# Optimization experiments

Measured on AMD Instinct MI355X. Metric: run time of the kernel, lower is better.

The kernel has to match this reference:

```python
"""Hybrid parallel-branch diffusion backbone: DEPTH layers over latent tokens with a context prefix.

Inputs:
  x      (BATCH, SEQ, D_MODEL)      noisy latent tokens on a flattened grid (row = t // GRID_W, col = t % GRID_W)
  c      (BATCH, D_MODEL)           per-sample conditioning vector (timestep + pooled condition)
  ctx    (BATCH, CTX_LEN, D_MODEL)  context tokens (no grid, no position)
  c_ctx  (D_MODEL,)                 learned constant conditioning vector for context tokens
  per-layer parameters stacked along a leading DEPTH axis.
Output:
  (BATCH, SEQ, D_MODEL) latent stream after the final RMSNorm.

Each layer: adaLN-modulated RMSNorm -> one combined input projection whose columns feed four parallel
mixers (GQA attention with qk-RMSNorm and 2-D axial rotary, short gated conv, grouped 2-D Fourier
mixing, multi-scale centred pooling) plus four per-channel sigmoid branch gates -> per-branch
projections to D_MODEL -> gated sum -> one output projection -> adaLN gate + residual; then an
adaLN-modulated ConvFFN (gated MLP with centred depthwise width-3 conv) + residual. Context tokens go
through the same weights, modulated by c_ctx, and only read context; latent queries attend to latent
plus all context keys in one softmax.
"""
import jax, jax.numpy as jnp
from jax import lax

D_MODEL = 1024
BATCH = 8
SEQ = 2048
DEPTH = 2

CTX_LEN = 256
GRID_W = 64
NORM_EPS = 1e-6

N_HEADS = 8
N_KV_HEADS = 2
HEAD_DIM = 64
Q_GROUP = N_HEADS // N_KV_HEADS
Q_WIDTH = N_HEADS * HEAD_DIM
KV_WIDTH = N_KV_HEADS * HEAD_DIM
ROPE_THETA = 10000.0
AXIS_PAIRS = HEAD_DIM // 4
Q_BLOCK = 128

SC_WIDTH = 256
FOURIER_GROUPS = 4
FOURIER_WIDTH = 256
FOURIER_GROUP = FOURIER_WIDTH // FOURIER_GROUPS
POOL_WINDOWS = (2, 4, 8, 16)
POOL_WIDTH = 256
POOL_GROUP = POOL_WIDTH // len(POOL_WINDOWS)

N_BRANCHES = 4
D_FF = 2816

OFF_Q = 0
OFF_K = OFF_Q + Q_WIDTH
OFF_V = OFF_K + KV_WIDTH
OFF_SC = OFF_V + KV_WIDTH
OFF_F = OFF_SC + 3 * SC_WIDTH
OFF_P = OFF_F + FOURIER_WIDTH
OFF_G = OFF_P + POOL_WIDTH
IN_WIDTH = OFF_G + N_BRANCHES * D_MODEL


def rmsnorm(x, g):
    xf = x.astype(jnp.float32)
    y = xf * lax.rsqrt(jnp.mean(xf * xf, axis=-1, keepdims=True) + NORM_EPS)
    return (y * g.astype(jnp.float32)).astype(x.dtype)


def adaln(cvec, w_mod, b_mod):
    m = jax.nn.silu(cvec) @ w_mod + b_mod
    return m.reshape(cvec.shape[0], 6, D_MODEL)


def modulate(h, shift, scale):
    return h * (1.0 + scale[:, None, :]) + shift[:, None, :]


def dwconv3(x, w):
    xp = jnp.pad(x, ((0, 0), (1, 1), (0, 0)))
    return xp[:, :-2] * w[0] + xp[:, 1:-1] * w[1] + xp[:, 2:] * w[2]


def axial_rope(n):
    rows = n // GRID_W
    row = jnp.repeat(jnp.arange(rows), GRID_W).astype(jnp.float32)
    col = jnp.tile(jnp.arange(GRID_W), rows).astype(jnp.float32)
    inv = ROPE_THETA ** (-jnp.arange(AXIS_PAIRS, dtype=jnp.float32) / AXIS_PAIRS)
    ang = jnp.stack([row[:, None] * inv, col[:, None] * inv], axis=1)
    ang = ang[None, :, None, :, None, :]
    return jnp.cos(ang), jnp.sin(ang)


def apply_rope(x, cos, sin):
    b, n, h, _ = x.shape
    xr = x.astype(jnp.float32).reshape(b, n, h, 2, 2, AXIS_PAIRS)
    rot = jnp.concatenate([-xr[..., 1:2, :], xr[..., 0:1, :]], axis=-2)
    return (xr * cos + rot * sin).reshape(b, n, h, HEAD_DIM).astype(x.dtype)


def kv_heads(z_kv, k_gain):
    b, n, _ = z_kv.shape
    k = rmsnorm(z_kv[..., :KV_WIDTH].reshape(b, n, N_KV_HEADS, HEAD_DIM), k_gain)
    v = z_kv[..., KV_WIDTH:].reshape(b, n, N_KV_HEADS, HEAD_DIM)
    return k, v


def attend_blocked(q, k, v):
    b, n, _, _ = q.shape
    nb = n // Q_BLOCK
    qb = q.reshape(b, nb, Q_BLOCK, N_KV_HEADS, Q_GROUP, HEAD_DIM).transpose(1, 0, 2, 3, 4, 5)
    scale = HEAD_DIM ** -0.5

    def one_block(qq):
        s = jnp.einsum("bqkgd,bskd->bkgqs", qq, k).astype(jnp.float32) * scale
        p = jax.nn.softmax(s, axis=-1).astype(v.dtype)
        return jnp.einsum("bkgqs,bskd->bqkgd", p, v)

    o = lax.map(one_block, qb)
    return o.transpose(1, 0, 2, 3, 4, 5).reshape(b, n, Q_WIDTH)


def pool_minus_identity(x):
    _, n, _ = x.shape
    xf = x.astype(jnp.float32)
    cs = jnp.pad(jnp.cumsum(xf, axis=1), ((0, 0), (1, 0), (0, 0)))
    t = jnp.arange(n)
    outs = []
    for gi, w in enumerate(POOL_WINDOWS):
        left, right = (w - 1) // 2, w // 2
        lo = jnp.maximum(t - left, 0)
        hi = jnp.minimum(t + right + 1, n)
        sl = slice(gi * POOL_GROUP, (gi + 1) * POOL_GROUP)
        csg = cs[..., sl]
        cnt = (hi - lo).astype(jnp.float32)[None, :, None]
        mean = (jnp.take(csg, hi, axis=1) - jnp.take(csg, lo, axis=1)) / cnt
        outs.append(mean - xf[..., sl])
    return jnp.concatenate(outs, axis=-1).astype(x.dtype)


def token_mixers(z, k, v, q_gain, conv_sc, pool_mat, pool_scale,
                 w_br_attn, w_br_sc, w_br_f, w_br_p, w_out, rope, ctx_kv):
    b, n, _ = z.shape
    q = rmsnorm(z[..., OFF_Q:OFF_K].reshape(b, n, N_HEADS, HEAD_DIM), q_gain)
    if rope is not None:
        cos, sin = rope
        q = apply_rope(q, cos, sin)
        k = apply_rope(k, cos, sin)
    if ctx_kv is not None:
        k = jnp.concatenate([k, ctx_kv[0]], axis=1)
        v = jnp.concatenate([v, ctx_kv[1]], axis=1)
    o_attn = attend_blocked(q, k, v) @ w_br_attn
    zs = z[..., OFF_SC:OFF_F]
    gb, gc, xs = zs[..., :SC_WIDTH], zs[..., SC_WIDTH:2 * SC_WIDTH], zs[..., 2 * SC_WIDTH:]
    o_sc = (gb * dwconv3(gc * xs, conv_sc)) @ w_br_sc
    xg = z[..., OFF_F:OFF_P].astype(jnp.float32).reshape(b, n, FOURIER_GROUPS, FOURIER_GROUP)
    xfour = jnp.fft.fft2(xg, axes=(1, 3), norm="ortho").real.astype(z.dtype).reshape(b, n, FOURIER_WIDTH)
    o_f = xfour @ w_br_f
    pooled = pool_minus_identity(z[..., OFF_P:OFF_G]).reshape(b, n, len(POOL_WINDOWS), POOL_GROUP)
    yp = jnp.einsum("bngc,gcd->bngd", pooled, pool_mat).reshape(b, n, POOL_WIDTH) * pool_scale
    o_p = yp @ w_br_p
    g = jax.nn.sigmoid(z[..., OFF_G:].reshape(b, n, N_BRANCHES, D_MODEL))
    y = g[:, :, 0] * o_attn + g[:, :, 1] * o_sc + g[:, :, 2] * o_f + g[:, :, 3] * o_p
    return y @ w_out


def conv_ffn(h, w_up, conv_w, w_down):
    u = dwconv3(h @ w_up, conv_w)
    a, bval = u[..., :D_FF], u[..., D_FF:]
    return (jax.nn.silu(a) * bval) @ w_down


def setup_inputs(seed: int = 0) -> dict:
    key = jax.random.key(seed)
    ks = jax.random.split(key, 24)
    f32 = jnp.float32

    def nrm(k, shape, scale):
        return jax.random.normal(k, shape, f32) * scale

    L, D = DEPTH, D_MODEL
    return {
        "x": nrm(ks[0], (BATCH, SEQ, D), 1.0),
        "c": nrm(ks[1], (BATCH, D), 1.0),
        "ctx": nrm(ks[2], (BATCH, CTX_LEN, D), 1.0),
        "c_ctx": nrm(ks[3], (D,), 1.0),
        "w_mod": nrm(ks[4], (L, D, 6 * D), 0.5 * D ** -0.5),
        "b_mod": nrm(ks[5], (L, 6 * D), 0.02),
        "norm1": 1.0 + nrm(ks[6], (L, D), 0.02),
        "norm2": 1.0 + nrm(ks[7], (L, D), 0.02),
        "w_in": nrm(ks[8], (L, D, IN_WIDTH), D ** -0.5),
        "conv_sc": nrm(ks[9], (L, 3, SC_WIDTH), 3 ** -0.5),
        "qk_gain": 1.0 + nrm(ks[10], (L, 2, HEAD_DIM), 0.02),
        "pool_mat": nrm(ks[11], (L, len(POOL_WINDOWS), POOL_GROUP, POOL_GROUP), POOL_GROUP ** -0.5),
        "pool_scale": 1.0 + nrm(ks[12], (L, POOL_WIDTH), 0.02),
        "w_br_attn": nrm(ks[13], (L, Q_WIDTH, D), Q_WIDTH ** -0.5),
        "w_br_sc": nrm(ks[14], (L, SC_WIDTH, D), SC_WIDTH ** -0.5),
        "w_br_f": nrm(ks[15], (L, FOURIER_WIDTH, D), FOURIER_WIDTH ** -0.5),
        "w_br_p": nrm(ks[16], (L, POOL_WIDTH, D), POOL_WIDTH ** -0.5),
        "w_out": nrm(ks[17], (L, D, D), D ** -0.5),
        "w_up": nrm(ks[18], (L, D, 2 * D_FF), D ** -0.5),
        "w_conv_ffn": nrm(ks[19], (L, 3, 2 * D_FF), 3 ** -0.5),
        "w_down": nrm(ks[20], (L, D_FF, D), D_FF ** -0.5),
        "final_norm": 1.0 + nrm(ks[21], (D,), 0.02),
    }


def reference(x, c, ctx, c_ctx, w_mod, b_mod, norm1, norm2, w_in, conv_sc, qk_gain, pool_mat,
              pool_scale, w_br_attn, w_br_sc, w_br_f, w_br_p, w_out, w_up, w_conv_ffn, w_down, final_norm):
    rope = axial_rope(x.shape[1])
    lat, cx = x, ctx
    for l in range(DEPTH):
        m_lat = adaln(c, w_mod[l], b_mod[l])
        m_ctx = adaln(c_ctx[None], w_mod[l], b_mod[l])
        q_gain, k_gain = qk_gain[l, 0], qk_gain[l, 1]
        mixer_params = (q_gain, conv_sc[l], pool_mat[l], pool_scale[l],
                        w_br_attn[l], w_br_sc[l], w_br_f[l], w_br_p[l], w_out[l])
        last = l == DEPTH - 1

        hc = modulate(rmsnorm(cx, norm1[l]), m_ctx[:, 0], m_ctx[:, 1])
        if last:
            kc, vc = kv_heads(hc @ w_in[l][:, OFF_K:OFF_SC], k_gain)
        else:
            zc = hc @ w_in[l]
            kc, vc = kv_heads(zc[..., OFF_K:OFF_SC], k_gain)

        hl = modulate(rmsnorm(lat, norm1[l]), m_lat[:, 0], m_lat[:, 1])
        zl = hl @ w_in[l]
        kl, vl = kv_heads(zl[..., OFF_K:OFF_SC], k_gain)
        lat = lat + m_lat[:, 2][:, None, :] * token_mixers(zl, kl, vl, *mixer_params, rope, (kc, vc))
        hf = modulate(rmsnorm(lat, norm2[l]), m_lat[:, 3], m_lat[:, 4])
        lat = lat + m_lat[:, 5][:, None, :] * conv_ffn(hf, w_up[l], w_conv_ffn[l], w_down[l])

        if not last:
            cx = cx + m_ctx[:, 2][:, None, :] * token_mixers(zc, kc, vc, *mixer_params, None, None)
            hfc = modulate(rmsnorm(cx, norm2[l]), m_ctx[:, 3], m_ctx[:, 4])
            cx = cx + m_ctx[:, 5][:, None, :] * conv_ffn(hfc, w_up[l], w_conv_ffn[l], w_down[l])
    return rmsnorm(lat, final_norm)
```

## Files before the change

kernel.hip:

```cpp
#include <hip/hip_runtime.h>
#include <hip/hip_cooperative_groups.h>
#include <cstdio>
#include <cstdint>
namespace cg = cooperative_groups;

#define LAS __attribute__((address_space(3)))
#define DI __device__ __forceinline__
typedef unsigned short bf16_t;
typedef short bf16x8 __attribute__((ext_vector_type(8)));
typedef short s16x4 __attribute__((ext_vector_type(4)));
typedef float f32x4 __attribute__((ext_vector_type(4)));
typedef float f32x2_t __attribute__((ext_vector_type(2)));
typedef float f32x16 __attribute__((ext_vector_type(16)));
typedef unsigned u32x4 __attribute__((ext_vector_type(4)));
typedef unsigned u32x2 __attribute__((ext_vector_type(2)));
typedef __bf16 bf16x2_t __attribute__((ext_vector_type(2)));

constexpr int D = 1024, SEQ = 2048, NB = 8, CTXL = 256;
constexpr int ML = NB * SEQ;
constexpr int MC = NB * CTXL;
constexpr int MT = ML + MC;
constexpr int INW = 6144, DFF = 2816, UPW = 5632;
constexpr int NZ = 6400;
constexpr int SKV = SEQ + CTXL;
constexpr float EPS = 1e-6f;

constexpr size_t MiB = 1u << 20;
constexpr size_t WS_CTL = 0;
constexpr size_t WS_MODS = 64 * 1024;
constexpr size_t MODS_BYTES = 2 * 9 * 6144 * 4;
constexpr size_t WS_ROPE = 1 * MiB;
constexpr size_t WS_CX = 2 * MiB;
constexpr size_t WS_FML = 10 * MiB;
constexpr size_t WS_FMC = 26 * MiB;
constexpr size_t WS_WIN = 27 * MiB;
constexpr size_t WS_WBR = WS_WIN + (size_t)NZ * 1024 * 2;
constexpr size_t WS_WOUT = 42 * MiB;
constexpr size_t WS_H = 44 * MiB;
constexpr size_t WS_ACT4 = 44 * MiB;
constexpr size_t WS_ZQ = 89 * MiB;
constexpr size_t WS_ZS = 107 * MiB;
constexpr size_t WS_ZP = 134 * MiB;
constexpr size_t WS_KB = 143 * MiB;
constexpr size_t WS_VT = WS_KB + (size_t)NB * 2 * SKV * 64 * 2;
constexpr size_t WS_YTL = 152 * MiB;
constexpr size_t WS_YTC = 168 * MiB;
constexpr size_t WS_G8 = 170 * MiB;
constexpr size_t WS_PY = 134 * MiB;
constexpr size_t WS_Y = 89 * MiB;
constexpr size_t WS_ACT = 89 * MiB;
constexpr size_t WS_WUP = 226 * MiB;
constexpr size_t WS_WDN = 237 * MiB;
constexpr size_t WS_RAW = 243 * MiB;
constexpr size_t WS_END = 256 * MiB;
static_assert(WS_WBR + 1024 * 1280 * 2 <= WS_WOUT && WS_VT + (size_t)NB * 2 * SKV * 64 * 2 <= WS_YTL, "ws map");
static_assert(WS_G8 + (size_t)MT * 4096 <= WS_WDN + 6 * MiB && WS_RAW + 288ull * 4 * UPW * 2 <= WS_END, "ws map");
static_assert(WS_ACT + (size_t)MT * DFF * 2 <= WS_WUP, "ws map");

constexpr int LDS_BYTES = 131072 + 4096;

DI unsigned cvtpk(float lo, float hi) { f32x2_t v = {lo, hi}; bf16x2_t b = __builtin_convertvector(v, bf16x2_t); return __builtin_bit_cast(unsigned, b); }
DI float bflo(unsigned u) { return __uint_as_float(u << 16); }
DI float bfhi(unsigned u) { return __uint_as_float(u & 0xffff0000u); }
DI float wave_sum(float v) {
#pragma unroll
    for (int o = 1; o < 64; o <<= 1) v += __shfl_xor(v, o);
    return v;
}
DI int tid_() { int t; asm volatile("v_mov_b32 %0, %1" : "=v"(t) : "v"((int)threadIdx.x)); return t; }
DI float sigmoidf_(float v) { return 1.0f / (1.0f + __expf(-v)); }

struct Params { const float* in[22]; float* out; unsigned char* ws; };
typedef const __attribute__((address_space(4))) Params* KP;
DI KP getp() { KP q = (KP)__builtin_amdgcn_kernarg_segment_ptr(); asm volatile("" : "+s"(q)); return q; }

namespace pg8 {
constexpr int BM = 256, BK = 64, HALF = 128, HTB = HALF * BK * 2, STAGE_BYTES = 8 * HTB, NXCD = 8, WGM = 8;
DI int lds_byte(int r, int c) { const int st = (r >> 4) * 2 + (c >> 5), rr = r & 15, cc = c & 31, ob = rr * 64 + cc * 2; return st * 1024 + (ob ^ (((ob >> 9) & 1) << 5)); }
DI void stage_rc(int b, int& R, int& C) { const int st = b / 1024, sb = b % 1024, swz = sb ^ (((sb >> 9) & 1) << 5); R = (st >> 1) * 16 + swz / 64; C = (st & 1) * 32 + (swz % 64) / 2; }
DI int perm32(int rho) { const int n = rho >> 4, i = rho & 15; return 8 * (i >> 2) + 4 * n + (i & 3); }

struct Unit { int pm, pn, koff, nt, tag; };
struct Gemm { const bf16_t* A; const bf16_t* Bt; int lda, ldb; };

struct Sched {
    int nM, nN, nwg, G, c, nx, xpm0, xpn, sub, nt;
    DI void init(int nM_, int nN_, int G_, int c_, int nt_) { nM = nM_; nN = nN_; nwg = nM * nN; G = G_; c = c_; nx = 0; xpm0 = 0; xpn = 0; sub = 1; nt = nt_; }
    DI bool next(int i, Unit& u) const {
        int ti = i, s = 0;
        if (sub == 4) { ti = i >> 2; s = i & 3; }
        const long L = (long)ti * G + c;
        if (L < nwg) {
            int wgid = (int)L; { const int q = nwg / NXCD, r = nwg % NXCD, xcd = wgid % NXCD, off = wgid / NXCD; wgid = (xcd < r ? xcd * (q + 1) : r * (q + 1) + (xcd - r) * q) + off; }
            const int nig = WGM * nN, gid = wgid / nig, fm = gid * WGM, gsz = (nM - fm) < WGM ? (nM - fm) : WGM;
            u.pm = fm + ((wgid % nig) % gsz); u.pn = (wgid % nig) / gsz;
        } else if (L - nwg < nx) { u.pm = xpm0 + (int)(L - nwg); u.pn = xpn; }
        else return false;
        if (sub == 4) { u.tag = s; u.koff = (s == 0) ? 0 : 256 + 256 * s; u.nt = (s == 0) ? 8 : 4; }
        else { u.tag = 0; u.koff = 0; u.nt = nt; }
        return true;
    }
};

typedef f32x4 Acc[2][2][4][2];
DI void zero_acc(Acc& acc) {
#pragma unroll
    for (int a = 0; a < 2; ++a)
#pragma unroll
        for (int b = 0; b < 2; ++b)
#pragma unroll
            for (int m = 0; m < 4; ++m)
#pragma unroll
// ... 392 lines not shown
    const float* pm = q->in[11] + (size_t)l * 4 * 64 * 64; const float* psc = q->in[12] + (size_t)l * 256; const float* wp = q->in[16] + (size_t)l * 256 * D;
    for (int e = gt; e < 256 * 1024; e += NGT) {
        const int n = e & 1023, gc = e >> 10, g = gc >> 6;
        float a = 0.f;
#pragma unroll 8
        for (int d = 0; d < 64; ++d) a += pm[(size_t)gc * 64 + d] * psc[g * 64 + d] * wp[(size_t)(g * 64 + d) * D + n];
        WbrT[(size_t)n * 1280 + 1024 + gc] = (bf16_t)(cvtpk(a, 0.f) & 0xffff);
    }
    __syncthreads();
}

DI void conv_ffn(int l, LAS unsigned char* lds, int G) {
    KP q = getp(); unsigned char* ws = q->ws;
    const int tid = tid_(), lane = tid & 63, wave = tid >> 6;
    const int gw = blockIdx.x * 8 + wave, NGW = G * 8;
    LAS float* scr = (LAS float*)(lds + wave * 8448);
    bf16_t* WupT = (bf16_t*)(ws + WS_WUP); bf16_t* WdnT = (bf16_t*)(ws + WS_WDN);
    constexpr int I_U = 16 * 176, I_D = 44 * 32;
    for (int it = gw; it < I_U + I_D; it += NGW) {
        int r = it;
        if (r < I_U) { const int kb = r / 176, nb = r % 176, n0 = nb * 32; transpose_item(q->in[18] + (size_t)l * D * UPW, UPW, kb * 64, n0, WupT, wup_dest(n0), 1024, 0, scr, lane); continue; } r -= I_U;
        { const int kb = r / 32, nb = r % 32; transpose_item(q->in[20] + (size_t)l * DFF * D, D, kb * 64, nb * 32, WdnT, nb * 32, DFF, 0, scr, lane); }
    }
}

DI void norm_row(const float* xrow, const float* gain, const float* shift, const float* scale, bf16_t* orow, int lane) {
    const f32x4* xr = (const f32x4*)xrow + lane;
    f32x4 v[4]; float s = 0.f;
#pragma unroll
    for (int j = 0; j < 4; ++j) { v[j] = xr[64 * j]; s += (v[j][0] * v[j][0] + v[j][1] * v[j][1]) + (v[j][2] * v[j][2] + v[j][3] * v[j][3]); }
    const float rstd = rsqrtf(wave_sum(s) * (1.0f / D) + EPS);
#pragma unroll
    for (int j = 0; j < 4; ++j) {
        const int c = 256 * j + 4 * lane;
        const f32x4 g = *(const f32x4*)(gain + c), sh = *(const f32x4*)(shift + c), sc = *(const f32x4*)(scale + c);
        const f32x4 y = (v[j] * rstd) * g;
        const f32x4 h = y * (1.0f + sc) + sh;
        u32x2 w; w.x = cvtpk(h[0], h[1]); w.y = cvtpk(h[2], h[3]);
        *(u32x2*)(orow + c) = w;
    }
}
DI void norm_phase(const float* srcL, const float* srcC, bool do_ctx, const float* gain, const float* mods, int si, bf16_t* H, int G) {
    const int tid = tid_(), lane = tid & 63, wave = tid >> 6;
    const int gw = blockIdx.x * 8 + wave, NGW = G * 8;
    const int nrows = do_ctx ? MT : ML;
    for (int r = gw; r < nrows; r += NGW) {
        const float* x; const float* md;
        if (r < ML) { x = srcL + (size_t)r * D; md = mods + (size_t)(r >> 11) * 6144; }
        else { x = srcC + (size_t)(r - ML) * D; md = mods + (size_t)8 * 6144; }
        norm_row(x, gain, md + si * 1024, md + (si + 1) * 1024, H + (size_t)r * D, lane);
    }
}

DI void attn_unit(LAS unsigned char* lds, const bf16_t* ZQ, const bf16_t* KB, const bf16_t* VT, bf16_t* ACT4, int b, int g, int qrow0, int key0, int nkt) {
    const int tid = tid_(), wave = tid >> 6, lane = tid & 63, r32 = lane & 31, h = lane >> 5;
    const int head = g * 4 + (wave >> 1);
    const int qrow = qrow0 + (wave & 1) * 32 + r32;
    constexpr int PITCH = 144, TB = 64 * PITCH;
    bf16x8 qf[4];
#pragma unroll
    for (int s = 0; s < 4; ++s) qf[s] = *(const bf16x8*)(ZQ + (size_t)qrow * 512 + head * 64 + 16 * s + 8 * h);
    f32x16 o0, o1;
#pragma unroll
    for (int i = 0; i < 16; ++i) { o0[i] = 0.f; o1[i] = 0.f; }
    float m_run = -1e30f, l_run = 0.f;
    const bf16_t* kbase = KB + ((size_t)(b * 2 + g) * SKV + key0) * 64;
    const bf16_t* vbase = VT + ((size_t)(b * 2 + g) * 64) * SKV + key0;
    const int srow = tid >> 3, sch = tid & 7;
    u32x4 kreg = *(const u32x4*)(kbase + (size_t)srow * 64 + sch * 8);
    u32x4 vreg = *(const u32x4*)(vbase + (size_t)srow * SKV + sch * 8);
    __syncthreads();
    *(LAS u32x4*)(lds + srow * PITCH + sch * 16) = kreg;
    *(LAS u32x4*)(lds + 2 * TB + srow * PITCH + sch * 16) = vreg;
    __syncthreads();
    for (int t = 0; t < nkt; ++t) {
        const int cur = t & 1;
        if (t + 1 < nkt) {
            kreg = *(const u32x4*)(kbase + ((size_t)(t + 1) * 64 + srow) * 64 + sch * 8);
            vreg = *(const u32x4*)(vbase + (size_t)srow * SKV + (t + 1) * 64 + sch * 8);
        }
        const LAS unsigned char* kl = lds + cur * TB;
        const LAS unsigned char* vl = lds + 2 * TB + cur * TB;
        f32x16 p0, p1;
#pragma unroll
        for (int i = 0; i < 16; ++i) { p0[i] = 0.f; p1[i] = 0.f; }
#pragma unroll
        for (int s = 0; s < 4; ++s) {
            const bf16x8 ka = *(const LAS bf16x8*)(kl + r32 * PITCH + (16 * s + 8 * h) * 2);
            const bf16x8 kb2 = *(const LAS bf16x8*)(kl + (32 + r32) * PITCH + (16 * s + 8 * h) * 2);
            p0 = __builtin_amdgcn_mfma_f32_32x32x16_bf16(ka, qf[s], p0, 0, 0, 0);
            p1 = __builtin_amdgcn_mfma_f32_32x32x16_bf16(kb2, qf[s], p1, 0, 0, 0);
        }
        float mx = p0[0];
#pragma unroll
        for (int i = 1; i < 16; ++i) mx = fmaxf(mx, p0[i]);
#pragma unroll
        for (int i = 0; i < 16; ++i) mx = fmaxf(mx, p1[i]);
        mx = fmaxf(mx, __shfl_xor(mx, 32));
        const float m_new = fmaxf(m_run, mx);
        const float alpha = __builtin_amdgcn_exp2f(m_run - m_new);
        m_run = m_new;
        float rs = 0.f;
#pragma unroll
        for (int i = 0; i < 16; ++i) { p0[i] = __builtin_amdgcn_exp2f(p0[i] - m_new); p1[i] = __builtin_amdgcn_exp2f(p1[i] - m_new); rs += p0[i] + p1[i]; }
        l_run = l_run * alpha + rs;
#pragma unroll
        for (int i = 0; i < 16; ++i) { o0[i] *= alpha; o1[i] *= alpha; }
#pragma unroll
        for (int kb = 0; kb < 2; ++kb)
#pragma unroll
            for (int s2 = 0; s2 < 2; ++s2) {
                u32x4 pw;
                if (kb == 0) { pw.x = cvtpk(p0[8 * s2 + 0], p0[8 * s2 + 1]); pw.y = cvtpk(p0[8 * s2 + 2], p0[8 * s2 + 3]); pw.z = cvtpk(p0[8 * s2 + 4], p0[8 * s2 + 5]); pw.w = cvtpk(p0[8 * s2 + 6], p0[8 * s2 + 7]); }
                else { pw.x = cvtpk(p1[8 * s2 + 0], p1[8 * s2 + 1]); pw.y = cvtpk(p1[8 * s2 + 2], p1[8 * s2 + 3]); pw.z = cvtpk(p1[8 * s2 + 4], p1[8 * s2 + 5]); pw.w = cvtpk(p1[8 * s2 + 6], p1[8 * s2 + 7]); }
                const bf16x8 pb = __builtin_bit_cast(bf16x8, pw);
                const int kk = 32 * kb + 16 * s2 + 4 * h;
                {
                    const u32x2 lo = *(const LAS u32x2*)(vl + r32 * PITCH + kk * 2), hi = *(const LAS u32x2*)(vl + r32 * PITCH + (kk + 8) * 2);
                    u32x4 vw; vw.x = lo.x; vw.y = lo.y; vw.z = hi.x; vw.w = hi.y;
                    o0 = __builtin_amdgcn_mfma_f32_32x32x16_bf16(__builtin_bit_cast(bf16x8, vw), pb, o0, 0, 0, 0);
                }
                {
                    const u32x2 lo = *(const LAS u32x2*)(vl + (32 + r32) * PITCH + kk * 2), hi = *(const LAS u32x2*)(vl + (32 + r32) * PITCH + (kk + 8) * 2);
                    u32x4 vw; vw.x = lo.x; vw.y = lo.y; vw.z = hi.x; vw.w = hi.y;
                    o1 = __builtin_amdgcn_mfma_f32_32x32x16_bf16(__builtin_bit_cast(bf16x8, vw), pb, o1, 0, 0, 0);
                }
            }
        if (t + 1 < nkt) {
            *(LAS u32x4*)(lds + (cur ^ 1) * TB + srow * PITCH + sch * 16) = kreg;
            *(LAS u32x4*)(lds + 2 * TB + (cur ^ 1) * TB + srow * PITCH + sch * 16) = vreg;
        }
        __syncthreads();
    }
    const float lt = l_run + __shfl_xor(l_run, 32);
    const float inv = 1.0f / lt;
    bf16_t* orow = ACT4 + (size_t)qrow * 1280 + head * 64;
#pragma unroll
    for (int g4 = 0; g4 < 4; ++g4) {
        u32x2 w; w.x = cvtpk(o0[4 * g4] * inv, o0[4 * g4 + 1] * inv); w.y = cvtpk(o0[4 * g4 + 2] * inv, o0[4 * g4 + 3] * inv);
        *(u32x2*)(orow + 8 * g4 + 4 * h) = w;
        u32x2 w2; w2.x = cvtpk(o1[4 * g4] * inv, o1[4 * g4 + 1] * inv); w2.y = cvtpk(o1[4 * g4 + 2] * inv, o1[4 * g4 + 3] * inv);
        *(u32x2*)(orow + 32 + 8 * g4 + 4 * h) = w2;
    }
}

DI void scpool_phase(const bf16_t* ZS, const bf16_t* ZP, bf16_t* ACT4, const float* convw, int nrows, int G) {
    const int tid = tid_(), lane = tid & 63, wave = tid >> 6;
    const int gw = blockIdx.x * 8 + wave, NGW = G * 8;
    for (int r = gw; r < nrows; r += NGW) {
        int t, N; if (r < ML) { t = r & 2047; N = SEQ; } else { t = (r - ML) & 255; N = CTXL; }
        if (lane < 32) {
            const int c = lane * 8;
            float a[8];
#pragma unroll
            for (int j = 0; j < 8; ++j) a[j] = 0.f;
#pragma unroll
            for (int dt = -1; dt <= 1; ++dt) {
                if (t + dt >= 0 && t + dt < N) {
                    const bf16_t* row = ZS + (size_t)(r + dt) * 768;
                    const u32x4 gc = *(const u32x4*)(row + 256 + c), xs = *(const u32x4*)(row + 512 + c);
                    const f32x4 w0 = *(const f32x4*)(convw + (dt + 1) * 256 + c), w1 = *(const f32x4*)(convw + (dt + 1) * 256 + c + 4);
                    a[0] += w0[0] * bflo(gc.x) * bflo(xs.x); a[1] += w0[1] * bfhi(gc.x) * bfhi(xs.x);
                    a[2] += w0[2] * bflo(gc.y) * bflo(xs.y); a[3] += w0[3] * bfhi(gc.y) * bfhi(xs.y);
                    a[4] += w1[0] * bflo(gc.z) * bflo(xs.z); a[5] += w1[1] * bfhi(gc.z) * bfhi(xs.z);
                    a[6] += w1[2] * bflo(gc.w) * bflo(xs.w); a[7] += w1[3] * bfhi(gc.w) * bfhi(xs.w);
                }
            }
            const u32x4 gb = *(const u32x4*)(ZS + (size_t)r * 768 + c);
            u32x4 w; w.x = cvtpk(bflo(gb.x) * a[0], bfhi(gb.x) * a[1]); w.y = cvtpk(bflo(gb.y) * a[2], bfhi(gb.y) * a[3]);
            w.z = cvtpk(bflo(gb.z) * a[4], bfhi(gb.z) * a[5]); w.w = cvtpk(bflo(gb.w) * a[6], bfhi(gb.w) * a[7]);
            *(u32x4*)(ACT4 + (size_t)r * 1280 + 512 + c) = w;
        } else {
            const int c = (lane - 32) * 8, gi = c >> 6, wdw = 2 << gi, left = (wdw - 1) >> 1, right = wdw >> 1;
            const int lo = (t - left) > 0 ? (t - left) : 0, hi = (t + right + 1) < N ? (t + right + 1) : N;
            float a[8];
#pragma unroll
            for (int j = 0; j < 8; ++j) a[j] = 0.f;
            u32x4 pv[16];
#pragma unroll
            for (int i = 0; i < 16; ++i) { int tt = lo + i; tt = tt < hi ? tt : (hi - 1); pv[i] = *(const u32x4*)(ZP + (size_t)(r - t + tt) * 256 + c); }
#pragma unroll
            for (int i = 0; i < 16; ++i) if (lo + i < hi) {
                const u32x4 v = pv[i];
                a[0] += bflo(v.x); a[1] += bfhi(v.x); a[2] += bflo(v.y); a[3] += bfhi(v.y); a[4] += bflo(v.z); a[5] += bfhi(v.z); a[6] += bflo(v.w); a[7] += bfhi(v.w);
            }
// ... 117 lines not shown
    }
    for (int e = gt; e < 2048 * 512; e += NGT) {
        const int k1 = e >> 9, c8 = e & 511, part = c8 >> 8, n0 = (c8 & 255) * 8;
        float v[8];
#pragma unroll
        for (int j = 0; j < 8; ++j) { const int mm = (k1 * (n0 + j)) & 2047; float sn, cs; sincospif((float)mm * (1.0f / 1024.0f), &sn, &cs); v[j] = (part ? -sn : cs) * 0.022097086912079608f; }
        u32x4 w; w.x = cvtpk(v[0], v[1]); w.y = cvtpk(v[2], v[3]); w.z = cvtpk(v[4], v[5]); w.w = cvtpk(v[6], v[7]);
        *(u32x4*)(FML + (size_t)k1 * 4096 + part * 2048 + n0) = w;
    }
    for (int e = gt; e < 256 * 64; e += NGT) {
        const int k1 = e >> 6, c8 = e & 63, part = c8 >> 5, n0 = (c8 & 31) * 8;
        float v[8];
#pragma unroll
        for (int j = 0; j < 8; ++j) { const int mm = (k1 * (n0 + j)) & 255; float sn, cs; sincospif((float)mm * (1.0f / 128.0f), &sn, &cs); v[j] = (part ? -sn : cs) * 0.0625f; }
        u32x4 w; w.x = cvtpk(v[0], v[1]); w.y = cvtpk(v[2], v[3]); w.z = cvtpk(v[4], v[5]); w.w = cvtpk(v[6], v[7]);
        *(u32x4*)(FMC + (size_t)k1 * 512 + part * 256 + n0) = w;
    }
}
DI void ph_norm(int l, int which, bool do_ctx) {
    KP q = getp(); unsigned char* ws = q->ws;
    const float* MODS = (const float*)(ws + WS_MODS);
    const float* srcL = (l == 0 && which == 0) ? q->in[0] : (const float*)q->out;
    const float* srcC = (l == 0 && which == 0) ? q->in[2] : (const float*)(ws + WS_CX);
    norm_phase(srcL, srcC, do_ctx, q->in[which ? 7 : 6] + l * D, MODS + (size_t)l * 9 * INW, which ? 3 : 0, (bf16_t*)(ws + WS_H), gridDim.x);
}
DI void ph2(int l, LAS unsigned char* lds) {
    KP q = getp(); unsigned char* ws = q->ws;
    const int G = gridDim.x, cu = blockIdx.x;
    pg8::Gemm g{(const bf16_t*)(ws + WS_H), (const bf16_t*)(ws + WS_WIN), 1024, 1024};
    pg8::Sched S;
    if (l == 0) S.init(72, 25, G, cu, 16);
    else { S.init(64, 25, G, cu, 16); S.nx = 8; S.xpm0 = 64; S.xpn = 2; }
    float* ROPEC = (float*)(ws + WS_ROPE);
    EpiZ E{(bf16_t*)(ws + WS_ZQ), (bf16_t*)(ws + WS_ZS), (bf16_t*)(ws + WS_ZP), (bf16_t*)(ws + WS_KB), (bf16_t*)(ws + WS_VT), (bf16_t*)(ws + WS_YTL), (bf16_t*)(ws + WS_YTC), ws + WS_G8,
           ROPEC, ROPEC + 2048 * 32, q->in[10] + l * 128, q->in[10] + l * 128 + 64};
    pg8::gemm_phase<EpiZ, true>(lds, g, S, E);
}
DI void ph3_dft(int l, LAS unsigned char* lds) {
    KP q = getp(); unsigned char* ws = q->ws;
    const int G = gridDim.x, cu = blockIdx.x;
    const int nsub = (l == 0) ? 2 : 1;
#pragma nounroll
    for (int j = 0; j < nsub; ++j) {
        pg8::Gemm g; pg8::Sched S; EpiDft E;
        if (j == 0) { g = pg8::Gemm{(const bf16_t*)(ws + WS_FML), (const bf16_t*)(ws + WS_YTL), 4096, 4096}; S.init(8, 8, G, cu, 64); E = EpiDft{(bf16_t*)(ws + WS_ACT4), 0, SEQ}; }
        else { g = pg8::Gemm{(const bf16_t*)(ws + WS_FMC), (const bf16_t*)(ws + WS_YTC), 512, 512}; S.init(1, 8, G, (cu + G - 64) % G, 8); E = EpiDft{(bf16_t*)(ws + WS_ACT4), ML, CTXL}; }
        pg8::gemm_phase<EpiDft, true>(lds, g, S, E);
    }
}
DI void ph3_attn(int l, LAS unsigned char* lds) {
    KP q = getp(); unsigned char* ws = q->ws;
    const int G = gridDim.x, cu = blockIdx.x;
    const bf16_t* ZQ = (const bf16_t*)(ws + WS_ZQ); const bf16_t* KB = (const bf16_t*)(ws + WS_KB); const bf16_t* VT = (const bf16_t*)(ws + WS_VT); bf16_t* ACT4 = (bf16_t*)(ws + WS_ACT4);
    int a0, step;
    if (G > 64) { if (cu < 64) { a0 = cu; step = 1 << 20; } else { a0 = cu; step = G - 64; } } else { a0 = cu; step = G; }
#pragma nounroll
    for (int a = a0; a < 512; a += step) attn_unit(lds, ZQ, KB, VT, ACT4, a >> 6, (a >> 5) & 1, (a >> 6) * SEQ + (a & 31) * 64, 0, 36);
    if (l == 0) {
#pragma nounroll
        for (int a = (cu + 64) % G; a < 64; a += G) attn_unit(lds, ZQ, KB, VT, ACT4, a >> 3, (a >> 2) & 1, ML + (a >> 3) * CTXL + (a & 3) * 64, SEQ, 4);
    }
}
DI void ph3_scpool(int l) {
    KP q = getp(); unsigned char* ws = q->ws;
    scpool_phase((const bf16_t*)(ws + WS_ZS), (const bf16_t*)(ws + WS_ZP), (bf16_t*)(ws + WS_ACT4), q->in[9] + l * 768, l == 0 ? MT : ML, gridDim.x);
}
DI void ph4(int l, LAS unsigned char* lds) {
    KP q = getp(); unsigned char* ws = q->ws;
    const int G = gridDim.x, cu = blockIdx.x;
    pg8::Gemm g{(const bf16_t*)(ws + WS_ACT4), (const bf16_t*)(ws + WS_WBR), 1280, 1280};
    pg8::Sched S; S.init(l == 0 ? 72 : 64, 4, G, cu, 8); S.sub = 4;
    EpiBr E{ws + WS_G8, (bf16_t*)(ws + WS_Y), ws + WS_PY + (size_t)cu * 131072};
    pg8::gemm_phase<EpiBr, true>(lds, g, S, E);
}
DI void ph_res(int l, int which, LAS unsigned char* lds) {
    KP q = getp(); unsigned char* ws = q->ws;
    const int G = gridDim.x, cu = blockIdx.x;
    const float* mods = (const float*)(ws + WS_MODS) + (size_t)l * 9 * INW;
    float* OUT = q->out; float* CX = (float*)(ws + WS_CX);
    pg8::Gemm g; pg8::Sched S; EpiRes E;
    if (which == 0) {
        g = pg8::Gemm{(const bf16_t*)(ws + WS_Y), (const bf16_t*)(ws + WS_WOUT), 1024, 1024}; S.init(l == 0 ? 72 : 64, 4, G, cu, 16);
        E = EpiRes{(l == 0) ? q->in[0] : (const float*)OUT, OUT, (l == 0) ? q->in[2] : (const float*)CX, CX, mods + 2 * 1024};
    } else {
        g = pg8::Gemm{(const bf16_t*)(ws + WS_ACT), (const bf16_t*)(ws + WS_WDN), DFF, DFF}; S.init(l == 0 ? 72 : 64, 4, G, cu, 44);
        E = EpiRes{OUT, OUT, CX, CX, mods + 5 * 1024};
    }
    pg8::gemm_phase<EpiRes, true>(lds, g, S, E);
}
DI void ph7(int l, LAS unsigned char* lds) {
    KP q = getp(); unsigned char* ws = q->ws;
    const int G = gridDim.x, cu = blockIdx.x;
    pg8::Gemm g{(const bf16_t*)(ws + WS_H), (const bf16_t*)(ws + WS_WUP), 1024, 1024};
    pg8::Sched S; S.init(l == 0 ? 72 : 64, 22, G, cu, 16);
    EpiUp E{(bf16_t*)(ws + WS_ACT), (bf16_t*)(ws + WS_RAW), q->in[19] + (size_t)l * 3 * UPW};
    pg8::gemm_phase<EpiUp, true>(lds, g, S, E);
}
DI void ph7b(int l) {
    KP q = getp(); unsigned char* ws = q->ws;
    fixup_phase((const bf16_t*)(ws + WS_RAW), (bf16_t*)(ws + WS_ACT), q->in[19] + (size_t)l * 3 * UPW, l == 0 ? 288 : 256, gridDim.x);
}
DI void ph_final() {
    KP q = getp();
    const int tid = tid_(), lane = tid & 63, gw = blockIdx.x * 8 + (tid >> 6), NGW = gridDim.x * 8;
    const float* fg = q->in[21]; float* OUT = q->out;
    for (int r = gw; r < ML; r += NGW) {
        f32x4* xr = (f32x4*)(OUT + (size_t)r * D) + lane;
        f32x4 v[4]; float s = 0.f;
#pragma unroll
        for (int j = 0; j < 4; ++j) { v[j] = xr[64 * j]; s += (v[j][0] * v[j][0] + v[j][1] * v[j][1]) + (v[j][2] * v[j][2] + v[j][3] * v[j][3]); }
        const float rstd = rsqrtf(wave_sum(s) * (1.0f / D) + EPS);
#pragma unroll
        for (int j = 0; j < 4; ++j) { const f32x4 gg = *(const f32x4*)(fg + 256 * j + 4 * lane); xr[64 * j] = (v[j] * rstd) * gg; }
    }
}

__global__ void __launch_bounds__(512, 2) mega(Params p) {
    extern __shared__ __attribute__((aligned(16))) unsigned char lds_raw[];
    LAS unsigned char* lds = (LAS unsigned char*)lds_raw;
    cg::grid_group grid = cg::this_grid();
    volatile LAS unsigned* xst = (volatile LAS unsigned*)(lds + 131072 + 64);
    if (threadIdx.x < 2) xst[threadIdx.x] = 0u;
    __syncthreads();
    { KP q = getp(); xb_post((unsigned*)(q->ws + WS_CTL)); }
#define GBAR() do { KP q_ = getp(); xcd_barrier((unsigned*)(q_->ws + WS_CTL), xst); } while (0)
    ph0(lds);
    grid.sync();
    ph_norm(0, 0, true);
    conv_mixer(0, lds, gridDim.x);
    GBAR();
#pragma nounroll
    for (int l = 0; l < 2; ++l) {
        ph2(l, lds);
        GBAR();
        ph3_dft(l, lds);
        ph3_attn(l, lds);
        ph3_scpool(l);
        GBAR();
        ph4(l, lds);
        GBAR();
        ph_res(l, 0, lds);
        GBAR();
        ph_norm(l, 1, l == 0);
        conv_ffn(l, lds, gridDim.x);
        if (l == 0) conv_mixer(1, lds, gridDim.x);
        GBAR();
        ph7(l, lds);
        GBAR();
        ph7b(l);
        GBAR();
        ph_res(l, 1, lds);
        GBAR();
        if (l == 0) { ph_norm(1, 0, true); GBAR(); }
        else ph_final();
    }
#undef GBAR
}

extern "C" void kernel_launch(void* const* d_in, const int* in_sizes, int n_in, void* d_out, int out_size, void* d_ws, size_t ws_size, hipStream_t stream) {
    static int grid_blocks = 0;
    if (grid_blocks == 0) {
        if (n_in != 22 || ws_size < WS_END) { fprintf(stderr, "kernel_launch: unexpected inputs (n_in %d, ws %zu)\n", n_in, ws_size); grid_blocks = -1; return; }
        int dev = 0, cus = 0, per_cu = 0;
        (void)hipGetDevice(&dev);
        (void)hipDeviceGetAttribute(&cus, hipDeviceAttributeMultiprocessorCount, dev);
        if (hipFuncSetAttribute((const void*)mega, hipFuncAttributeMaxDynamicSharedMemorySize, LDS_BYTES) != hipSuccess) { fprintf(stderr, "kernel_launch: hipFuncSetAttribute failed\n"); }
        if (hipOccupancyMaxActiveBlocksPerMultiprocessor(&per_cu, (const void*)mega, 512, LDS_BYTES) != hipSuccess || per_cu < 1) { fprintf(stderr, "kernel_launch: occupancy query gave %d\n", per_cu); per_cu = 1; }
        (void)hipGetLastError();
        grid_blocks = cus * 1;
        fprintf(stderr, "kernel_launch: cus %d per_cu %d grid %d ws %zu\n", cus, per_cu, grid_blocks, ws_size);
    }
    if (grid_blocks < 0) return;
    (void)hipMemsetAsync((char*)d_ws + WS_CTL, 0, WS_MODS + MODS_BYTES, stream);
    Params p{};
    for (int i = 0; i < 22; ++i) p.in[i] = (const float*)d_in[i];
    p.out = (float*)d_out; p.ws = (unsigned char*)d_ws;
    void* args[] = {&p};
    hipError_t e = hipLaunchCooperativeKernel((void*)mega, dim3(grid_blocks), dim3(512), args, LDS_BYTES, stream);
    if (e != hipSuccess) fprintf(stderr, "cooperative launch failed: %s (grid %d)\n", hipGetErrorString(e), grid_blocks);
}
```

Baseline: 2.531 ms.

## Software-pipeline attention QK/softmax and skip online max when logits provably bounded

Restructures the attention inner loop so the QK MFMAs for the next key tile are issued while the current tile's softmax and PV run. K is prefetched three tiles ahead and V two tiles ahead, using ping-pong score registers. A runtime check on the qk-norm gains proves the logits are bounded, and when they are, the per-tile max, rescale and shuffle are skipped. The latent-attention work split for 256 blocks is also redistributed across blocks 64 and up, and repeat macros are added for per-phase timing (all set to 1). This costs extra registers and relies on the bound check for numerical safety.

```diff
diff --git a/kernel.hip b/kernel.hip
--- a/kernel.hip
+++ b/kernel.hip
@@ -58,6 +58,13 @@
 static_assert(WS_ACT + (size_t)MT * DFF * 2 <= WS_WUP, "ws map");
 
 constexpr int LDS_BYTES = 131072 + 4096;
+#define REP_P2 1
+#define REP_DFT 1
+#define REP_ATTN 1
+#define REP_SCP 1
+#define REP_P4 1
+#define REP_P7 1
+#define REP_NORM 1
 
 DI unsigned cvtpk(float lo, float hi) { f32x2_t v = {lo, hi}; bf16x2_t b = __builtin_convertvector(v, bf16x2_t); return __builtin_bit_cast(unsigned, b); }
 DI float bflo(unsigned u) { return __uint_as_float(u << 16); }
@@ -556,7 +563,68 @@
     }
 }
 
-DI void attn_unit(LAS unsigned char* lds, const bf16_t* ZQ, const bf16_t* KB, const bf16_t* VT, bf16_t* ACT4, int b, int g, int qrow0, int key0, int nkt) {
+DI void attn_qk(f32x16& p0, f32x16& p1, const LAS unsigned char* kl, const bf16x8 (&qf)[4], int r32, int h) {
+    constexpr int PITCH = 144;
+#pragma unroll
+    for (int i = 0; i < 16; ++i) { p0[i] = 0.f; p1[i] = 0.f; }
+#pragma unroll
+    for (int s = 0; s < 4; ++s) {
+        const bf16x8 ka = *(const LAS bf16x8*)(kl + r32 * PITCH + (16 * s + 8 * h) * 2);
+        const bf16x8 kb2 = *(const LAS bf16x8*)(kl + (32 + r32) * PITCH + (16 * s + 8 * h) * 2);
+        p0 = __builtin_amdgcn_mfma_f32_32x32x16_bf16(ka, qf[s], p0, 0, 0, 0);
+        p1 = __builtin_amdgcn_mfma_f32_32x32x16_bf16(kb2, qf[s], p1, 0, 0, 0);
+    }
+}
+#define ATTN_ITER(FAST, t, PC0, PC1, PN0, PN1, KW, VW, KL, VL) do { \
+        const int cur = (t) & 1; \
+        if ((t) + 3 < nkt) KL = *(const u32x4*)(kbase + ((size_t)((t) + 3) * 64 + srow) * 64 + sch * 8); \
+        if ((t) + 2 < nkt) VL = *(const u32x4*)(vbase + (size_t)srow * SKV + ((t) + 2) * 64 + sch * 8); \
+        if ((t) + 1 < nkt) attn_qk(PN0, PN1, lds + (cur ^ 1) * TB, qf, r32, h); \
+        if (FAST) {                                           \
+            f32x2_t rs = {0.f, 0.f}; \
+            _Pragma("unroll") for (int i = 0; i < 16; i += 2) { \
+                f32x2_t a0, a1; \
+                a0.x = __builtin_amdgcn_exp2f(PC0[i]); a0.y = __builtin_amdgcn_exp2f(PC0[i + 1]); a1.x = __builtin_amdgcn_exp2f(PC1[i]); a1.y = __builtin_amdgcn_exp2f(PC1[i + 1]); \
+                PC0[i] = a0.x; PC0[i + 1] = a0.y; PC1[i] = a1.x; PC1[i + 1] = a1.y; rs += a0 + a1; } \
+            l_run += rs.x + rs.y; \
+        } else { \
+        float mx0 = fmaxf(PC0[0], PC1[0]), mx1 = fmaxf(PC0[1], PC1[1]); \
+        _Pragma("unroll") for (int i = 2; i < 16; i += 2) { mx0 = fmaxf(mx0, fmaxf(PC0[i], PC1[i])); mx1 = fmaxf(mx1, fmaxf(PC0[i + 1], PC1[i + 1])); } \
+        float mx = fmaxf(mx0, mx1); \
+        mx = fmaxf(mx, __shfl_xor(mx, 32)); \
+        const float m_new = fmaxf(m_run, mx); \
+        const float alpha = __builtin_amdgcn_exp2f(m_run - m_new); \
+        m_run = m_new; \
+        const f32x2_t mm = {m_new, m_new}; \
+        f32x2_t rs = {0.f, 0.f}; \
+        _Pragma("unroll") for (int i = 0; i < 16; i += 2) { \
+            f32x2_t a0 = (f32x2_t){PC0[i], PC0[i + 1]} - mm, a1 = (f32x2_t){PC1[i], PC1[i + 1]} - mm; \
+            a0.x = __builtin_amdgcn_exp2f(a0.x); a0.y = __builtin_amdgcn_exp2f(a0.y); a1.x = __builtin_amdgcn_exp2f(a1.x); a1.y = __builtin_amdgcn_exp2f(a1.y); \
+            PC0[i] = a0.x; PC0[i + 1] = a0.y; PC1[i] = a1.x; PC1[i + 1] = a1.y; rs += a0 + a1; } \
+        l_run = l_run * alpha + (rs.x + rs.y); \
+        _Pragma("unroll") for (int i = 0; i < 16; ++i) { o0[i] *= alpha; o1[i] *= alpha; } \
+        } \
+        const LAS unsigned char* vl = lds + 2 * TB + cur * TB; \
+        _Pragma("unroll") for (int kb = 0; kb < 2; ++kb) \
+        _Pragma("unroll") for (int s2 = 0; s2 < 2; ++s2) { \
+                u32x4 pw; \
+                if (kb == 0) { pw.x = cvtpk(PC0[8 * s2 + 0], PC0[8 * s2 + 1]); pw.y = cvtpk(PC0[8 * s2 + 2], PC0[8 * s2 + 3]); pw.z = cvtpk(PC0[8 * s2 + 4], PC0[8 * s2 + 5]); pw.w = cvtpk(PC0[8 * s2 + 6], PC0[8 * s2 + 7]); } \
+                else { pw.x = cvtpk(PC1[8 * s2 + 0], PC1[8 * s2 + 1]); pw.y = cvtpk(PC1[8 * s2 + 2], PC1[8 * s2 + 3]); pw.z = cvtpk(PC1[8 * s2 + 4], PC1[8 * s2 + 5]); pw.w = cvtpk(PC1[8 * s2 + 6], PC1[8 * s2 + 7]); } \
+                const bf16x8 pb = __builtin_bit_cast(bf16x8, pw); \
+                const int kk = 32 * kb + 16 * s2 + 4 * h; \
+                { const u32x2 lo = *(const LAS u32x2*)(vl + r32 * PITCH + kk * 2), hi = *(const LAS u32x2*)(vl + r32 * PITCH + (kk + 8) * 2); \
+                  u32x4 vw; vw.x = lo.x; vw.y = lo.y; vw.z = hi.x; vw.w = hi.y; \
+                  o0 = __builtin_amdgcn_mfma_f32_32x32x16_bf16(__builtin_bit_cast(bf16x8, vw), pb, o0, 0, 0, 0); } \
+                { const u32x2 lo = *(const LAS u32x2*)(vl + (32 + r32) * PITCH + kk * 2), hi = *(const LAS u32x2*)(vl + (32 + r32) * PITCH + (kk + 8) * 2); \
+                  u32x4 vw; vw.x = lo.x; vw.y = lo.y; vw.z = hi.x; vw.w = hi.y; \
+                  o1 = __builtin_amdgcn_mfma_f32_32x32x16_bf16(__builtin_bit_cast(bf16x8, vw), pb, o1, 0, 0, 0); } \
+            } \
+        if ((t) + 2 < nkt) *(LAS u32x4*)(lds + cur * TB + soff) = KW;                   \
+        if ((t) + 1 < nkt) *(LAS u32x4*)(lds + 2 * TB + (cur ^ 1) * TB + soff) = VW;    \
+        __syncthreads(); \
+    } while (0)
+
+DI void attn_unit(LAS unsigned char* lds, const bf16_t* ZQ, const bf16_t* KB, const bf16_t* VT, bf16_t* ACT4, int b, int g, int qrow0, int key0, int nkt, bool fast) {
     const int tid = tid_(), wave = tid >> 6, lane = tid & 63, r32 = lane & 31, h = lane >> 5;
     const int head = g * 4 + (wave >> 1);
     const int qrow = qrow0 + (wave & 1) * 32 + r32;
@@ -571,70 +639,35 @@
     const bf16_t* kbase = KB + ((size_t)(b * 2 + g) * SKV + key0) * 64;
     const bf16_t* vbase = VT + ((size_t)(b * 2 + g) * 64) * SKV + key0;
     const int srow = tid >> 3, sch = tid & 7;
-    u32x4 kreg = *(const u32x4*)(kbase + (size_t)srow * 64 + sch * 8);
-    u32x4 vreg = *(const u32x4*)(vbase + (size_t)srow * SKV + sch * 8);
+    const unsigned soff = (unsigned)(srow * PITCH + sch * 16);
+    u32x4 kA = *(const u32x4*)(kbase + (size_t)srow * 64 + sch * 8);
+    u32x4 vA = *(const u32x4*)(vbase + (size_t)srow * SKV + sch * 8);
+    u32x4 kB = *(const u32x4*)(kbase + ((size_t)64 + srow) * 64 + sch * 8);
+    u32x4 vB;
     __syncthreads();
-    *(LAS u32x4*)(lds + srow * PITCH + sch * 16) = kreg;
-    *(LAS u32x4*)(lds + 2 * TB + srow * PITCH + sch * 16) = vreg;
+    *(LAS u32x4*)(lds + soff) = kA;
+    *(LAS u32x4*)(lds + 2 * TB + soff) = vA;
+    *(LAS u32x4*)(lds + TB + soff) = kB;
+    if (nkt > 2) kA = *(const u32x4*)(kbase + ((size_t)128 + srow) * 64 + sch * 8);
+    vA = *(const u32x4*)(vbase + (size_t)srow * SKV + 64 + sch * 8);
+    vB = vA; kB = kA;
     __syncthreads();
-    for (int t = 0; t < nkt; ++t) {
-        const int cur = t & 1;
-        if (t + 1 < nkt) {
-            kreg = *(const u32x4*)(kbase + ((size_t)(t + 1) * 64 + srow) * 64 + sch * 8);
-            vreg = *(const u32x4*)(vbase + (size_t)srow * SKV + (t + 1) * 64 + sch * 8);
+    f32x16 pa0, pa1, pb0, pb1;
+    attn_qk(pa0, pa1, lds, qf, r32, h);
+#pragma unroll
+    for (int i = 0; i < 16; ++i) { pb0[i] = 0.f; pb1[i] = 0.f; }
+    if (fast) {
+#pragma nounroll
+        for (int t = 0; t < nkt; t += 2) {
+            ATTN_ITER(true, t, pa0, pa1, pb0, pb1, kA, vA, kB, vB);
+            ATTN_ITER(true, t + 1, pb0, pb1, pa0, pa1, kB, vB, kA, vA);
         }
-        const LAS unsigned char* kl = lds + cur * TB;
-        const LAS unsigned char* vl = lds + 2 * TB + cur * TB;
-        f32x16 p0, p1;
-#pragma unroll
-        for (int i = 0; i < 16; ++i) { p0[i] = 0.f; p1[i] = 0.f; }
-#pragma unroll
-        for (int s = 0; s < 4; ++s) {
-            const bf16x8 ka = *(const LAS bf16x8*)(kl + r32 * PITCH + (16 * s + 8 * h) * 2);
-            const bf16x8 kb2 = *(const LAS bf16x8*)(kl + (32 + r32) * PITCH + (16 * s + 8 * h) * 2);
-            p0 = __builtin_amdgcn_mfma_f32_32x32x16_bf16(ka, qf[s], p0, 0, 0, 0);
-            p1 = __builtin_amdgcn_mfma_f32_32x32x16_bf16(kb2, qf[s], p1, 0, 0, 0);
+    } else {
+#pragma nounroll
+        for (int t = 0; t < nkt; t += 2) {
+            ATTN_ITER(false, t, pa0, pa1, pb0, pb1, kA, vA, kB, vB);
+            ATTN_ITER(false, t + 1, pb0, pb1, pa0, pa1, kB, vB, kA, vA);
         }
-        float mx = p0[0];
-#pragma unroll
-        for (int i = 1; i < 16; ++i) mx = fmaxf(mx, p0[i]);
-#pragma unroll
-        for (int i = 0; i < 16; ++i) mx = fmaxf(mx, p1[i]);
-        mx = fmaxf(mx, __shfl_xor(mx, 32));
-        const float m_new = fmaxf(m_run, mx);
-        const float alpha = __builtin_amdgcn_exp2f(m_run - m_new);
-        m_run = m_new;
-        float rs = 0.f;
-#pragma unroll
-        for (int i = 0; i < 16; ++i) { p0[i] = __builtin_amdgcn_exp2f(p0[i] - m_new); p1[i] = __builtin_amdgcn_exp2f(p1[i] - m_new); rs += p0[i] + p1[i]; }
-        l_run = l_run * alpha + rs;
-#pragma unroll
-        for (int i = 0; i < 16; ++i) { o0[i] *= alpha; o1[i] *= alpha; }
-#pragma unroll
-        for (int kb = 0; kb < 2; ++kb)
-#pragma unroll
-            for (int s2 = 0; s2 < 2; ++s2) {
-                u32x4 pw;
-                if (kb == 0) { pw.x = cvtpk(p0[8 * s2 + 0], p0[8 * s2 + 1]); pw.y = cvtpk(p0[8 * s2 + 2], p0[8 * s2 + 3]); pw.z = cvtpk(p0[8 * s2 + 4], p0[8 * s2 + 5]); pw.w = cvtpk(p0[8 * s2 + 6], p0[8 * s2 + 7]); }
-                else { pw.x = cvtpk(p1[8 * s2 + 0], p1[8 * s2 + 1]); pw.y = cvtpk(p1[8 * s2 + 2], p1[8 * s2 + 3]); pw.z = cvtpk(p1[8 * s2 + 4], p1[8 * s2 + 5]); pw.w = cvtpk(p1[8 * s2 + 6], p1[8 * s2 + 7]); }
-                const bf16x8 pb = __builtin_bit_cast(bf16x8, pw);
-                const int kk = 32 * kb + 16 * s2 + 4 * h;
-                {
-                    const u32x2 lo = *(const LAS u32x2*)(vl + r32 * PITCH + kk * 2), hi = *(const LAS u32x2*)(vl + r32 * PITCH + (kk + 8) * 2);
-                    u32x4 vw; vw.x = lo.x; vw.y = lo.y; vw.z = hi.x; vw.w = hi.y;
-                    o0 = __builtin_amdgcn_mfma_f32_32x32x16_bf16(__builtin_bit_cast(bf16x8, vw), pb, o0, 0, 0, 0);
-                }
-                {
-                    const u32x2 lo = *(const LAS u32x2*)(vl + (32 + r32) * PITCH + kk * 2), hi = *(const LAS u32x2*)(vl + (32 + r32) * PITCH + (kk + 8) * 2);
-                    u32x4 vw; vw.x = lo.x; vw.y = lo.y; vw.z = hi.x; vw.w = hi.y;
-                    o1 = __builtin_amdgcn_mfma_f32_32x32x16_bf16(__builtin_bit_cast(bf16x8, vw), pb, o1, 0, 0, 0);
-                }
-            }
-        if (t + 1 < nkt) {
-            *(LAS u32x4*)(lds + (cur ^ 1) * TB + srow * PITCH + sch * 16) = kreg;
-            *(LAS u32x4*)(lds + 2 * TB + (cur ^ 1) * TB + srow * PITCH + sch * 16) = vreg;
-        }
-        __syncthreads();
     }
     const float lt = l_run + __shfl_xor(l_run, 32);
     const float inv = 1.0f / lt;
@@ -858,13 +891,28 @@
     KP q = getp(); unsigned char* ws = q->ws;
     const int G = gridDim.x, cu = blockIdx.x;
     const bf16_t* ZQ = (const bf16_t*)(ws + WS_ZQ); const bf16_t* KB = (const bf16_t*)(ws + WS_KB); const bf16_t* VT = (const bf16_t*)(ws + WS_VT); bf16_t* ACT4 = (bf16_t*)(ws + WS_ACT4);
-    int a0, step;
-    if (G > 64) { if (cu < 64) { a0 = cu; step = 1 << 20; } else { a0 = cu; step = G - 64; } } else { a0 = cu; step = G; }
+    bool fast;
+    {
+        const int ln = tid_() & 63;
+        float gq = fabsf(q->in[10][l * 128 + ln]), gk = fabsf(q->in[10][l * 128 + 64 + ln]);
+#pragma unroll
+        for (int o = 1; o < 64; o <<= 1) { gq = fmaxf(gq, __shfl_xor(gq, o)); gk = fmaxf(gk, __shfl_xor(gk, o)); }
+        const float bound = 11.5416f * gq * gk;
+        fast = __builtin_amdgcn_readfirstlane(bound <= 60.0f ? 1 : 0) != 0;
+    }
+    if (G == 256) {
+        if (cu >= 64) {
+            const int x = cu & 7, idx = (cu - 64) >> 3;
 #pragma nounroll
-    for (int a = a0; a < 512; a += step) attn_unit(lds, ZQ, KB, VT, ACT4, a >> 6, (a >> 5) & 1, (a >> 6) * SEQ + (a & 31) * 64, 0, 36);
+            for (int u = idx; u < 64; u += 24) { const int a = (2 * x + (u >> 5)) * 32 + (u & 31); attn_unit(lds, ZQ, KB, VT, ACT4, a >> 6, (a >> 5) & 1, (a >> 6) * SEQ + (a & 31) * 64, 0, 36, fast); }
+        }
+    } else {
+#pragma nounroll
+        for (int a = cu; a < 512; a += G) attn_unit(lds, ZQ, KB, VT, ACT4, a >> 6, (a >> 5) & 1, (a >> 6) * SEQ + (a & 31) * 64, 0, 36, fast);
+    }
     if (l == 0) {
 #pragma nounroll
-        for (int a = (cu + 64) % G; a < 64; a += G) attn_unit(lds, ZQ, KB, VT, ACT4, a >> 3, (a >> 2) & 1, ML + (a >> 3) * CTXL + (a & 3) * 64, SEQ, 4);
+        for (int a = (cu + 64) % G; a < 64; a += G) attn_unit(lds, ZQ, KB, VT, ACT4, a >> 3, (a >> 2) & 1, ML + (a >> 3) * CTXL + (a & 3) * 64, SEQ, 4, fast);
     }
 }
 DI void ph3_scpool(int l) {
@@ -937,21 +985,21 @@
     GBAR();
 #pragma nounroll
     for (int l = 0; l < 2; ++l) {
-        ph2(l, lds);
+        for (int rep = 0; rep < REP_P2; ++rep) ph2(l, lds);
         GBAR();
-        ph3_dft(l, lds);
-        ph3_attn(l, lds);
-        ph3_scpool(l);
+        for (int rep = 0; rep < REP_DFT; ++rep) ph3_dft(l, lds);
+        for (int rep = 0; rep < REP_ATTN; ++rep) ph3_attn(l, lds);
+        for (int rep = 0; rep < REP_SCP; ++rep) ph3_scpool(l);
         GBAR();
-        ph4(l, lds);
+        for (int rep = 0; rep < REP_P4; ++rep) ph4(l, lds);
         GBAR();
         ph_res(l, 0, lds);
         GBAR();
-        ph_norm(l, 1, l == 0);
+        for (int rep = 0; rep < REP_NORM; ++rep) ph_norm(l, 1, l == 0);
         conv_ffn(l, lds, gridDim.x);
         if (l == 0) conv_mixer(1, lds, gridDim.x);
         GBAR();
-        ph7(l, lds);
+        for (int rep = 0; rep < REP_P7; ++rep) ph7(l, lds);
         GBAR();
         ph7b(l);
         GBAR();
```

New measurement: 2.414 ms. 4.6% less time.
